# Kernel tuning notes

Measured on AMD Instinct MI355X. Metric: run time of the kernel, lower is better.

## Reference

```python
"""Hybrid bidirectional encoder trunk (DEPTH layers) with parallel head groups.

Each layer: h = RMSNorm_pre(x); one combined input projection of h is partitioned into
  [pool input u | pool gate zp | q | k | v | attention gate za];
  head group A: multi-scale centred pooling mixer (4 channel groups, windows 2/4/8/16,
    cumulative-sum means minus the token, per-group linear map, per-channel scale), gated by silu(zp);
  head group B: bidirectional differential attention (4 heads, two softmax maps per head,
    rotary positions, learned lambda, per-head RMSNorm, (1 - lambda_init) scaling), gated by silu(za);
  the two group outputs are concatenated and mapped by one output projection;
  x = x + RMSNorm_post(out).
The same parameter arrays process two request groups:
  x_prompt (BATCH, SEQ, D_MODEL) -> y_prompt (BATCH, SEQ, D_MODEL)
  x_sample (DEC_BATCH, DEC_SEQ, D_MODEL) -> y_sample (DEC_BATCH, DEC_SEQ, D_MODEL)
"""
import math
import jax, jax.numpy as jnp
from jax import lax

D_MODEL = 1024
BATCH = 2
SEQ = 16384
DEPTH = 2
DEC_BATCH = 8
DEC_SEQ = 4096

MIX_WIDTH = D_MODEL
POOL_WIDTH = MIX_WIDTH // 2
ATTN_WIDTH = MIX_WIDTH - POOL_WIDTH
POOL_WINDOWS = (2, 4, 8, 16)
N_POOL_GROUPS = len(POOL_WINDOWS)
POOL_GROUP_DIM = POOL_WIDTH // N_POOL_GROUPS
DIFF_HEAD_DIM = 64
N_HEADS = ATTN_WIDTH // (2 * DIFF_HEAD_DIM)
V_HEAD_DIM = 2 * DIFF_HEAD_DIM
ROPE_THETA = 10000.0
Q_BLOCK = 128
NORM_EPS = 1e-6
SUBLN_EPS = 1e-5
IN_WIDTH = 2 * POOL_WIDTH + 4 * ATTN_WIDTH
SPLIT_POINTS = (POOL_WIDTH, 2 * POOL_WIDTH, 2 * POOL_WIDTH + ATTN_WIDTH,
                2 * POOL_WIDTH + 2 * ATTN_WIDTH, 2 * POOL_WIDTH + 3 * ATTN_WIDTH)


def rms_norm(x, g, eps=NORM_EPS):
    xf = x.astype(jnp.float32)
    y = xf * lax.rsqrt(jnp.mean(xf * xf, axis=-1, keepdims=True) + eps)
    return (y * g.astype(jnp.float32)).astype(x.dtype)


def rope(x, S):
    dh = x.shape[-1]
    pos = jnp.arange(S, dtype=jnp.float32)
    inv_freq = ROPE_THETA ** (-jnp.arange(0, dh, 2, dtype=jnp.float32) / dh)
    ang = pos[:, None] * inv_freq[None, :]
    cos = jnp.concatenate([jnp.cos(ang), jnp.cos(ang)], -1)[None, :, None, None, :].astype(x.dtype)
    sin = jnp.concatenate([jnp.sin(ang), jnp.sin(ang)], -1)[None, :, None, None, :].astype(x.dtype)
    x1, x2 = jnp.split(x, 2, axis=-1)
    return x * cos + jnp.concatenate([-x2, x1], axis=-1) * sin


def multiscale_pool(u, pool_w, pool_scale):
    B, S, _ = u.shape
    uf = u.astype(jnp.float32).reshape(B, S, N_POOL_GROUPS, POOL_GROUP_DIM)
    cs = jnp.concatenate([jnp.zeros((B, 1, N_POOL_GROUPS, POOL_GROUP_DIM), jnp.float32),
                          jnp.cumsum(uf, axis=1)], axis=1)
    t = jnp.arange(S)
    means = []
    for g, w in enumerate(POOL_WINDOWS):
        lo = jnp.clip(t - w // 2, 0, S)
        hi = jnp.clip(t - w // 2 + w, 0, S)
        csg = cs[:, :, g]
        s = jnp.take(csg, hi, axis=1) - jnp.take(csg, lo, axis=1)
        means.append(s / (hi - lo).astype(jnp.float32)[None, :, None])
    diff = (jnp.stack(means, axis=2) - uf).astype(u.dtype)
    out = jnp.einsum('bsgc,gcd->bsgd', diff, pool_w).reshape(B, S, POOL_WIDTH)
    return out * pool_scale


def diff_attention(q, k, v, lam, subln_g, lambda_init):
    B, S, H, _, dh = q.shape
    nblk = S // Q_BLOCK
    qb = q.reshape(B, nblk, Q_BLOCK, H, 2, dh).transpose(1, 0, 2, 3, 4, 5)
    scale = dh ** -0.5

    def block(qblk):
        s = jnp.einsum('bqhcd,bkhcd->bhcqk', qblk, k,
                       preferred_element_type=jnp.float32) * scale
        p = jax.nn.softmax(s, axis=-1)
        a = p[:, :, 0] - lam * p[:, :, 1]
        return jnp.einsum('bhqk,bkhe->bqhe', a.astype(v.dtype), v)

    o = lax.map(block, qb)
    o = o.transpose(1, 0, 2, 3, 4).reshape(B, S, H, V_HEAD_DIM)
    o = rms_norm(o, subln_g, SUBLN_EPS) * (1.0 - lambda_init)
    return o.reshape(B, S, ATTN_WIDTH)


def layer(x, l, pre_g, w_in, pool_w, pool_scale, lq1, lk1, lq2, lk2, subln_g, w_out, post_g):
    B, S, _ = x.shape
    h = rms_norm(x, pre_g)
    proj = h @ w_in
    u, zp, q, k, v, za = jnp.split(proj, SPLIT_POINTS, axis=-1)
    pool_out = multiscale_pool(u, pool_w, pool_scale) * jax.nn.silu(zp)
    q = rope(q.reshape(B, S, N_HEADS, 2, DIFF_HEAD_DIM), S)
    k = rope(k.reshape(B, S, N_HEADS, 2, DIFF_HEAD_DIM), S)
    v = v.reshape(B, S, N_HEADS, V_HEAD_DIM)
    lambda_init = 0.8 - 0.6 * math.exp(-0.3 * l)
    lam = (jnp.exp(jnp.sum(lq1.astype(jnp.float32) * lk1.astype(jnp.float32)))
           - jnp.exp(jnp.sum(lq2.astype(jnp.float32) * lk2.astype(jnp.float32)))
           + lambda_init)
    attn_out = diff_attention(q, k, v, lam, subln_g, lambda_init) * jax.nn.silu(za)
    y = jnp.concatenate([pool_out, attn_out], axis=-1) @ w_out
    return x + rms_norm(y, post_g)


def trunk(x, pre_norm_g, w_in, pool_w, pool_scale, lambda_q1, lambda_k1,
          lambda_q2, lambda_k2, subln_g, w_out, post_norm_g):
    for l in range(DEPTH):
        x = layer(x, l, pre_norm_g[l], w_in[l], pool_w[l], pool_scale[l],
                  lambda_q1[l], lambda_k1[l], lambda_q2[l], lambda_k2[l],
                  subln_g[l], w_out[l], post_norm_g[l])
    return x


def setup_inputs(seed: int = 0) -> dict:
    key = jax.random.key(seed)
    ks = jax.random.split(key, 14)
    f32 = jnp.float32
    return {
        "x_prompt": jax.random.normal(ks[0], (BATCH, SEQ, D_MODEL), f32),
        "x_sample": jax.random.normal(ks[1], (DEC_BATCH, DEC_SEQ, D_MODEL), f32),
        "pre_norm_g": 1.0 + 0.02 * jax.random.normal(ks[2], (DEPTH, D_MODEL), f32),
        "w_in": jax.random.normal(ks[3], (DEPTH, D_MODEL, IN_WIDTH), f32) * D_MODEL ** -0.5,
        "pool_w": jax.random.normal(ks[4], (DEPTH, N_POOL_GROUPS, POOL_GROUP_DIM, POOL_GROUP_DIM), f32) * POOL_GROUP_DIM ** -0.5,
        "pool_scale": 1.0 + 0.02 * jax.random.normal(ks[5], (DEPTH, POOL_WIDTH), f32),
        "lambda_q1": 0.1 * jax.random.normal(ks[6], (DEPTH, DIFF_HEAD_DIM), f32),
        "lambda_k1": 0.1 * jax.random.normal(ks[7], (DEPTH, DIFF_HEAD_DIM), f32),
        "lambda_q2": 0.1 * jax.random.normal(ks[8], (DEPTH, DIFF_HEAD_DIM), f32),
        "lambda_k2": 0.1 * jax.random.normal(ks[9], (DEPTH, DIFF_HEAD_DIM), f32),
        "subln_g": 1.0 + 0.02 * jax.random.normal(ks[10], (DEPTH, V_HEAD_DIM), f32),
        "w_out": jax.random.normal(ks[11], (DEPTH, MIX_WIDTH, D_MODEL), f32) * MIX_WIDTH ** -0.5,
        "post_norm_g": 1.0 + 0.02 * jax.random.normal(ks[12], (DEPTH, D_MODEL), f32),
    }


def reference(x_prompt, x_sample, pre_norm_g, w_in, pool_w, pool_scale, lambda_q1, lambda_k1,
              lambda_q2, lambda_k2, subln_g, w_out, post_norm_g):
    y_prompt = trunk(x_prompt, pre_norm_g, w_in, pool_w, pool_scale, lambda_q1, lambda_k1,
                     lambda_q2, lambda_k2, subln_g, w_out, post_norm_g)
    y_sample = trunk(x_sample, pre_norm_g, w_in, pool_w, pool_scale, lambda_q1, lambda_k1,
                     lambda_q2, lambda_k2, subln_g, w_out, post_norm_g)
    return (y_prompt, y_sample)
```

## Files before the change

kernel.hip:

```cpp
#include <hip/hip_runtime.h>
#include <hip/hip_cooperative_groups.h>
#include <cstdio>
#include <cstdint>
namespace cg = cooperative_groups;

#ifndef REP_ATT
#define REP_ATT 0
#endif
#ifndef STAGGER_MAP
#define STAGGER_MAP 1
#endif
#ifndef REP_POST
#define REP_POST 0
#endif
#ifndef REP_GEMM
#define REP_GEMM 0
#endif
#ifndef MK_MULTI
#define MK_MULTI 0
#endif

typedef unsigned short bf16_t;
using bf16x8 = __attribute__((ext_vector_type(8))) short;
using s16x4  = __attribute__((ext_vector_type(4))) short;
// ... 206 lines not shown
    if (wr == 0) PG8_BAR;
    E(acc, cpm, cpn, wr, wc, fr, fq);
    if (!has_next) break;
#pragma unroll
    for (int a = 0; a < 2; ++a)
#pragma unroll
      for (int b = 0; b < 2; ++b)
#pragma unroll
        for (int m = 0; m < 4; ++m)
#pragma unroll
          for (int n = 0; n < 2; ++n) acc[a][b][m][n] = (f32x4){0.f, 0.f, 0.f, 0.f};
    cpm = npm; cpn = npn; cA = nA; cB = nB; ++ui;
    if (wr == 1) PG8_BAR;
  }
  PG8_WAIT_V(0);
  PG8_BAR;
#undef PG8_SA
#undef PG8_SB
#undef PG8_STAGE
#undef PG8_LDA
#undef PG8_LDB
#undef PG8_MMA
}

struct EpiIn {
  const float* rinv; const float* rope; bf16_t* proj; float* kmax2;
  __device__ __forceinline__ void operator()(const f32x4 (&acc)[2][2][4][2], int pm, int pn, int wr, int wc, int fr, int fq) const {
    const bool isrope = (pn >= 6 && pn <= 9); const float qs = (pn == 6 || pn == 7) ? QSCALE : 1.f;
    const bool isk = (pn == 8 || pn == 9);
    float kmx[2] = {0.f, 0.f};
    float ch[4], cl[4];
    if (isrope) {
#pragma unroll
      for (int jj = 0; jj < 4; ++jj) { const int i = (wc & 1) * 16 + fq * 4 + jj; ch[jj] = rope[2 * i]; cl[jj] = rope[2 * i + 1]; }
    }
#pragma unroll
    for (int ai = 0; ai < 2; ++ai)
#pragma unroll
      for (int m = 0; m < 4; ++m) {
        const int row = pm * BM + ai * HALF + wr * 64 + m * 16 + fr;
        const float ri = rinv[row];
        float cs[4], sn[4];
        if (isrope) {
          const float pos = (float)(row < TP ? (row & (S_P - 1)) : (row & (S_S - 1)));
#pragma unroll
          for (int jj = 0; jj < 4; ++jj) {
            const float h = pos * ch[jj], e = fmaf(pos, ch[jj], -h) + pos * cl[jj];
            const float rev = (h - floorf(h)) + e;
            sn[jj] = __builtin_amdgcn_sinf(rev); cs[jj] = __builtin_amdgcn_cosf(rev);
          }
        }
        bf16_t* rowp = proj + (size_t)row * NPROJ + pn * BM + wc * 32 + 8 * fq;
#pragma unroll
        for (int bj = 0; bj < 2; ++bj) {
          f32x4 v0 = acc[ai][bj][m][0] * ri, v1 = acc[ai][bj][m][1] * ri;
          if (isrope) {
#pragma unroll
            for (int jj = 0; jj < 4; ++jj) { const float a = v0[jj], b = v1[jj]; v0[jj] = (a * cs[jj] - b * sn[jj]) * qs; v1[jj] = (b * cs[jj] + a * sn[jj]) * qs; }
          }
          u32x4 w; w.x = cvtpk(v0[0], v0[1]); w.y = cvtpk(v0[2], v0[3]); w.z = cvtpk(v1[0], v1[1]); w.w = cvtpk(v1[2], v1[3]);
          *(u32x4*)(rowp + bj * HALF) = w;
          if (isk) { float ss = v0[0] * v0[0] + v0[1] * v0[1] + v0[2] * v0[2] + v0[3] * v0[3] + v1[0] * v1[0] + v1[1] * v1[1] + v1[2] * v1[2] + v1[3] * v1[3];
            ss += __shfl_xor(ss, 16); ss += __shfl_xor(ss, 32); kmx[bj] = fmaxf(kmx[bj], ss); }
        }
      }
    if (isk) {
      const int row0 = pm * BM, sq = row0 < TP ? (row0 >> 14) : 2 + ((row0 - TP) >> 12);
#pragma unroll
      for (int bj = 0; bj < 2; ++bj) { float v = kmx[bj];
        v = fmaxf(v, __shfl_xor(v, 1)); v = fmaxf(v, __shfl_xor(v, 2)); v = fmaxf(v, __shfl_xor(v, 4)); v = fmaxf(v, __shfl_xor(v, 8));
        if ((fr | fq) == 0) atomicMax((unsigned*)(kmax2 + (sq * 4 + (pn - 8) * 2 + bj) * 4 + wc), __float_as_uint(v)); }
    }
  }
};
struct EpiOut {
  bf16_t* proj;
  __device__ __forceinline__ void operator()(const f32x4 (&acc)[2][2][4][2], int pm, int pn, int wr, int wc, int fr, int fq) const {
#pragma unroll
    for (int ai = 0; ai < 2; ++ai)
#pragma unroll
      for (int m = 0; m < 4; ++m) {
        const int row = pm * BM + ai * HALF + wr * 64 + m * 16 + fr;
        bf16_t* rowp = proj + (size_t)row * NPROJ + C_U + pn * BM + wc * 32 + 8 * fq;
#pragma unroll
        for (int bj = 0; bj < 2; ++bj) { const f32x4 v0 = acc[ai][bj][m][0], v1 = acc[ai][bj][m][1];
          u32x4 w; w.x = cvtpk(v0[0], v0[1]); w.y = cvtpk(v0[2], v0[3]); w.z = cvtpk(v1[0], v1[1]); w.w = cvtpk(v1[2], v1[3]);
          *(u32x4*)(rowp + bj * HALF) = w; }
      }
  }
};
}

__device__ __forceinline__ void bf8_to_f(const u32x4 w, float* v) {
  v[0] = bflo(w.x); v[1] = bfhi(w.x); v[2] = bflo(w.y); v[3] = bfhi(w.y); v[4] = bflo(w.z); v[5] = bfhi(w.z); v[6] = bflo(w.w); v[7] = bfhi(w.w);
}
__device__ void pool_phase(const Params& p, int l, bool dry = false) {
  const int tid = opaque_tid(), c8 = tid & 63, tq = tid >> 6;
  const int g = c8 >> 4, hw = 1 << g;
  const float* sc = p.pool_scale + l * 512 + c8 * 8;
  float scl[8];
#pragma unroll
  for (int e = 0; e < 8; ++e) scl[e] = sc[e];
  for (int ch = blockIdx.x; ch < T_TOK / 128; ch += gridDim.x) {
    const int t0 = ch * 128 + tq * 16;
    const int S = t0 < TP ? S_P : S_S, pos0 = t0 & (S - 1), s0 = t0 - pos0;
    const bf16_t* ub = p.proj + (size_t)s0 * NPROJ + C_U + c8 * 8;
    float sum[8] = {0, 0, 0, 0, 0, 0, 0, 0};
#pragma unroll
    for (int j = 0; j < 16; ++j) {
      const int r = pos0 - hw + j; const bool ok = (j < 2 * hw) && r >= 0 && r < S; const int rc = min(max(r, 0), S - 1);
      float v[8]; bf8_to_f(*(const u32x4*)(ub + (size_t)rc * NPROJ), v); const float m = ok ? 1.f : 0.f;
#pragma unroll
      for (int e = 0; e < 8; ++e) sum[e] = fmaf(m, v[e], sum[e]);
    }
#pragma unroll
    for (int i4 = 0; i4 < 16; i4 += 4) {
      u32x4 wu[4], wz[4], wa[4], wsb[4];
#pragma unroll
      for (int q = 0; q < 4; ++q) {
        const int pos = pos0 + i4 + q, ra = pos + hw, rs = pos - hw;
        wu[q] = *(const u32x4*)(ub + (size_t)pos * NPROJ);
        wz[q] = *(const u32x4*)(p.proj + (size_t)(t0 + i4 + q) * NPROJ + C_ZP + c8 * 8);
        wa[q] = *(const u32x4*)(ub + (size_t)min(ra, S - 1) * NPROJ); wsb[q] = *(const u32x4*)(ub + (size_t)max(rs, 0) * NPROJ);
      }
#pragma unroll
      for (int q = 0; q < 4; ++q) {
        const int pos = pos0 + i4 + q, t = t0 + i4 + q;
        const int lo = max(pos - hw, 0), hi = min(pos + hw, S);
        const float inv = 1.f / (float)(hi - lo);
        float uc[8], z[8], va[8], vs[8], o[8];
        bf8_to_f(wu[q], uc); bf8_to_f(wz[q], z);
#pragma unroll
        for (int e = 0; e < 8; ++e) o[e] = (sum[e] * inv - uc[e]) * scl[e] * silu(z[e]);
        const u32x4 w = {cvtpk(o[0], o[1]), cvtpk(o[2], o[3]), cvtpk(o[4], o[5]), cvtpk(o[6], o[7])};
        if (!dry) *(u32x4*)(p.proj + (size_t)t * NPROJ + C_ZP + c8 * 8) = w;
        const int ra = pos + hw, rs = pos - hw; const float ma = ra < S ? 1.f : 0.f, ms = rs >= 0 ? 1.f : 0.f;
        bf8_to_f(wa[q], va); bf8_to_f(wsb[q], vs);
#pragma unroll
        for (int e = 0; e < 8; ++e) sum[e] = fmaf(ma, va[e], fmaf(-ms, vs[e], sum[e]));
      }
    }
  }
}

namespace at {
constexpr int KVBLK = 64, LDK = NPROJ;
constexpr size_t SHM_V = KVBLK * 128 * 2, SHM_K = KVBLK * 128 * 2;
constexpr float THRL = 11.5f;
#define KSWZ(row, colB) ((row) * 256 + ((colB) ^ (((row) & 7) << 4)))
__device__ __forceinline__ int crow(int r, int hi) { return (r & 3) + 8 * (r >> 2) + 4 * hi; }
template <bool SH> __device__ __forceinline__ void partialSM(f32x16& p0, f32x16& p1, float& m_reg, float& mn, float& alpha) {
  if constexpr (!SH) {
    alpha = 1.f;
#pragma unroll
    for (int r = 0; r < 16; ++r) { p0[r] = __builtin_amdgcn_exp2f(p0[r]); p1[r] = __builtin_amdgcn_exp2f(p1[r]); }
    return;
  }
  float pmax = p0[0];
#pragma unroll
  for (int r = 1; r < 16; ++r) pmax = fmaxf(pmax, p0[r]);
#pragma unroll
  for (int r = 0; r < 16; ++r) pmax = fmaxf(pmax, p1[r]);
  { auto rr = __builtin_amdgcn_permlane32_swap(__float_as_uint(pmax), __float_as_uint(pmax), false, false);
    pmax = fmaxf(__uint_as_float(rr[0]), __uint_as_float(rr[1])); }
  if (__builtin_expect(__all(pmax - m_reg <= THRL), 1)) { mn = m_reg; alpha = 1.f; }
  else { mn = fmaxf(m_reg, pmax); alpha = __builtin_amdgcn_exp2f(m_reg - mn); m_reg = mn; }
#pragma unroll
  for (int r = 0; r < 16; ++r) p0[r] = p0[r] - mn;
#pragma unroll
  for (int r = 0; r < 16; ++r) p1[r] = p1[r] - mn;
#pragma unroll
  for (int r = 0; r < 16; ++r) { p0[r] = __builtin_amdgcn_exp2f(p0[r]); p1[r] = __builtin_amdgcn_exp2f(p1[r]); }
}
template <bool SH> __device__ __forceinline__ void finishSM(f32x16& p0, f32x16& p1, float alpha, float& l_reg, bf16x8& pa0, bf16x8& pa1, bf16x8& pa2, bf16x8& pa3) {
  float ps = 0;
#pragma unroll
  for (int r = 0; r < 16; ++r) ps += p0[r];
#pragma unroll
  for (int r = 0; r < 16; ++r) ps += p1[r];
  { auto rr = __builtin_amdgcn_permlane32_swap(__float_as_uint(ps), __float_as_uint(ps), false, false);
    ps = __uint_as_float(rr[0]) + __uint_as_float(rr[1]); }
  if constexpr (SH) l_reg = l_reg * alpha + ps; else l_reg += ps;
#define PK4(P, BASE, OUT) do { unsigned a0 = cvtpk(P[BASE + 0], P[BASE + 1]), a1 = cvtpk(P[BASE + 2], P[BASE + 3]);   \
    unsigned b0 = cvtpk(P[BASE + 4], P[BASE + 5]), b1 = cvtpk(P[BASE + 6], P[BASE + 7]);                              \
    auto r0 = __builtin_amdgcn_permlane32_swap(a0, b0, false, false); auto r1 = __builtin_amdgcn_permlane32_swap(a1, b1, false, false); \
    u32x4 w = {r0[0], r1[0], r0[1], r1[1]}; OUT = *reinterpret_cast<bf16x8*>(&w); } while (0)
  PK4(p0, 0, pa0); PK4(p0, 8, pa1); PK4(p1, 0, pa2); PK4(p1, 8, pa3);
#undef PK4
}
__device__ __forceinline__ void qkt(f32x16& p0, f32x16& p1, const char* Ks, const bf16x8* qr, int r32, int hi, int mapB) {
  p0 = f32x16{}; p1 = f32x16{};
#pragma unroll
  for (int d0 = 0; d0 < 4; ++d0) { const int cb = (d0 * 16 + hi * 8) * 2 + mapB;
    bf16x8 b0 = *reinterpret_cast<const bf16x8*>(Ks + KSWZ(r32, cb));
    bf16x8 b1 = *reinterpret_cast<const bf16x8*>(Ks + KSWZ(32 + r32, cb));
    p0 = __builtin_amdgcn_mfma_f32_32x32x16_bf16(b0, qr[d0], p0, 0, 0, 0);
    p1 = __builtin_amdgcn_mfma_f32_32x32x16_bf16(b1, qr[d0], p1, 0, 0, 0); }
}
__device__ __forceinline__ int v_st(int k, int c) { const int kk = (k & ~0xC) | ((k & 4) << 1) | ((k & 8) >> 1); return ((kk >> 3) * 4 + (c >> 5)) * 512 + ((kk & 7) * 32 + (c & 31)) * 2; }
__device__ __forceinline__ int v_rd_base(int lane) { return ((lane & 3) << 3) | (((lane >> 2) & 3) << 6) | (((lane >> 4) & 1) << 5) | (((lane >> 5) & 1) << 8); }
constexpr int v_rd_off(int d0, int ks, int half) { return d0 * 512 + ks * 4096 + half * 2048; }
template <int OFF> __device__ __forceinline__ s16x4 tr_read(int vb) {
  s16x4 r; asm volatile("ds_read_b64_tr_b16 %0, %1 offset:%2" : "=&v"(r) : "v"(vb), "i"(OFF) : "memory"); return r;
}
template <int D0> __device__ __forceinline__ void pv_one(f32x16& od, int vb, bf16x8 pa0, bf16x8 pa1, bf16x8 pa2, bf16x8 pa3) {
  const s16x4 l0 = tr_read<v_rd_off(D0, 0, 0)>(vb), h0 = tr_read<v_rd_off(D0, 0, 1)>(vb), l1 = tr_read<v_rd_off(D0, 1, 0)>(vb), h1 = tr_read<v_rd_off(D0, 1, 1)>(vb);
  const s16x4 l2 = tr_read<v_rd_off(D0, 2, 0)>(vb), h2 = tr_read<v_rd_off(D0, 2, 1)>(vb), l3 = tr_read<v_rd_off(D0, 3, 0)>(vb), h3 = tr_read<v_rd_off(D0, 3, 1)>(vb);
  asm volatile("s_waitcnt lgkmcnt(0)" ::: "memory"); SBAR();
#define PK(L, H) (bf16x8){L[0], L[1], L[2], L[3], H[0], H[1], H[2], H[3]}
  od = __builtin_amdgcn_mfma_f32_32x32x16_bf16(pa0, PK(l0, h0), od, 0, 0, 0);
  od = __builtin_amdgcn_mfma_f32_32x32x16_bf16(pa1, PK(l1, h1), od, 0, 0, 0);
  od = __builtin_amdgcn_mfma_f32_32x32x16_bf16(pa2, PK(l2, h2), od, 0, 0, 0);
  od = __builtin_amdgcn_mfma_f32_32x32x16_bf16(pa3, PK(l3, h3), od, 0, 0, 0);
#undef PK
}
__device__ __forceinline__ void pv_d0(f32x16* o, int vb, bf16x8 pa0, bf16x8 pa1, bf16x8 pa2, bf16x8 pa3) {
  pv_one<0>(o[0], vb, pa0, pa1, pa2, pa3); pv_one<1>(o[1], vb, pa0, pa1, pa2, pa3); pv_one<2>(o[2], vb, pa0, pa1, pa2, pa3); pv_one<3>(o[3], vb, pa0, pa1, pa2, pa3);
}

template <bool SH> __device__ __forceinline__ void attn_unit(bf16_t* __restrict__ proj, int tok0, int kv0, int seq, int h, float lam, float oscale, const float* __restrict__ subg, char* lds, bool dry) {
  const int tid = opaque_tid(), wid = __builtin_amdgcn_readfirstlane(tid >> 6), lane = tid & 63, r32 = lane & 31, hi = lane >> 5;
  const int wq = wid & 3, mp = wid >> 2, mapB = mp * 128;
  constexpr int RING = 32768, NRING = 4;
  LAS char* ldsl = (LAS char*)lds;
  float* ws = (float*)(lds + NRING * RING) + wid * 64; float* li_l = ws; float* al_l = ws + 32;
  const bf16_t* Kh = proj + (size_t)kv0 * NPROJ + C_K + h * 128;
  const bf16_t* Vh = proj + (size_t)kv0 * NPROJ + C_V + h * 128;
  float m_reg = -1e30f, l_reg = 0; f32x16 o[4] = {}; bf16x8 qr[4];
  const bf16_t* Qw = proj + (size_t)(tok0 + wq * 32 + r32) * NPROJ + C_Q + h * 128 + mp * 64 + hi * 8;
#pragma unroll
  for (int d0 = 0; d0 < 4; ++d0) qr[d0] = *reinterpret_cast<const bf16x8*>(Qw + d0 * 16);
  int offK[2], offV[2];
#pragma unroll
  for (int i = 0; i < 2; ++i) {
    const int c = i * 512 + tid;
    { const int row = c >> 4, pc = c & 15, scn = pc ^ (row & 7); offK[i] = row * LDK + scn * 8; }
    { const int sub = c >> 5, kk = (sub >> 2) * 8 + ((c >> 2) & 7), col = (sub & 3) * 32 + (c & 3) * 8;
      const int k = (kk & ~0xC) | ((kk & 4) << 1) | ((kk & 8) >> 1); offV[i] = k * LDK + col; }
  }
  const int vbb = (int)(uintptr_t)ldsl + 16384 + v_rd_base(lane);
#define GLDS16(src, dst) __builtin_amdgcn_global_load_lds((const unsigned*)(src), (LAS unsigned*)(dst), 16, 0, 0)
#define DMA(t, b) do { const bf16_t* kg_ = Kh + (size_t)(t) * (KVBLK * LDK); const bf16_t* vg_ = Vh + (size_t)(t) * (KVBLK * LDK); LAS char* d_ = ldsl + (b) * RING + wid * 1024; \
    GLDS16(kg_ + offK[0], d_); GLDS16(kg_ + offK[1], d_ + 8192); GLDS16(vg_ + offV[0], d_ + 16384); GLDS16(vg_ + offV[1], d_ + 16384 + 8192); } while (0)
#define KBUF(b) ((const char*)lds + (b) * RING)
#define VBUF(b) (vbb + (b) * RING)
#define LANDED() do { asm volatile("s_waitcnt vmcnt(0)" ::: "memory"); __syncthreads(); } while (0)
#define RESC(a) do { if (SH && __any((a) < 1.f)) { if (hi == 0) al_l[r32] = (a); asm volatile("s_waitcnt lgkmcnt(0)" ::: "memory"); \
    _Pragma("unroll") for (int d = 0; d < 4; ++d) _Pragma("unroll") for (int r = 0; r < 16; ++r) o[d][r] *= al_l[crow(r, hi)]; } } while (0)
  f32x16 pA0, pA1, pB0, pB1; float mnA, mnB, alA, alB; bf16x8 pa0, pa1, pa2, pa3; const int NT = seq / KVBLK;
#define BLK_X(N0, N1, P0, P1, alP, t) do { SBAR(); __builtin_amdgcn_s_setprio(1); qkt(N0, N1, KBUF((t) & 3), qr, r32, hi, mapB); finishSM<SH>(P0, P1, alP, l_reg, pa0, pa1, pa2, pa3); __builtin_amdgcn_s_setprio(0); SBAR(); } while (0)
#define BLK_Y(C0, C1, mnC, alC, t) do { pv_d0(o, VBUF((t) & 3), pa0, pa1, pa2, pa3); partialSM<SH>(C0, C1, m_reg, mnC, alC); RESC(alC); } while (0)
  const int ty = STAGGER_MAP ? mp : (wid & 1);
  DMA(0, 0); LANDED();
  DMA(1, 1);
  if (ty == 0) {
    qkt(pA0, pA1, KBUF(0), qr, r32, hi, mapB); partialSM<SH>(pA0, pA1, m_reg, mnA, alA);
    LANDED();
    for (int j = 1; j + 1 < NT; j += 2) {
      DMA(j + 1, (j + 1) & 3); BLK_X(pB0, pB1, pA0, pA1, alA, j); BLK_Y(pB0, pB1, mnB, alB, j - 1); LANDED();
      DMA(j + 2, (j + 2) & 3); BLK_X(pA0, pA1, pB0, pB1, alB, j + 1); BLK_Y(pA0, pA1, mnA, alA, j); LANDED();
    }
    BLK_X(pB0, pB1, pA0, pA1, alA, NT - 1); BLK_Y(pB0, pB1, mnB, alB, NT - 2);
    finishSM<SH>(pB0, pB1, alB, l_reg, pa0, pa1, pa2, pa3); SBAR();
    pv_d0(o, VBUF((NT - 1) & 3), pa0, pa1, pa2, pa3);
  } else {
    qkt(pA0, pA1, KBUF(0), qr, r32, hi, mapB);
    LANDED();
    DMA(2, 2); partialSM<SH>(pA0, pA1, m_reg, mnA, alA); BLK_X(pB0, pB1, pA0, pA1, alA, 1); LANDED();
    for (int j = 2; j + 2 < NT; j += 2) {
      DMA(j + 1, (j + 1) & 3); BLK_Y(pB0, pB1, mnB, alB, j - 2); BLK_X(pA0, pA1, pB0, pB1, alB, j); LANDED();
      DMA(j + 2, (j + 2) & 3); BLK_Y(pA0, pA1, mnA, alA, j - 1); BLK_X(pB0, pB1, pA0, pA1, alA, j + 1); LANDED();
    }
    DMA(NT - 1, (NT - 1) & 3); BLK_Y(pB0, pB1, mnB, alB, NT - 4); BLK_X(pA0, pA1, pB0, pB1, alB, NT - 2); LANDED();
    BLK_Y(pA0, pA1, mnA, alA, NT - 3); BLK_X(pB0, pB1, pA0, pA1, alA, NT - 1);
    BLK_Y(pB0, pB1, mnB, alB, NT - 2);
    finishSM<SH>(pB0, pB1, alB, l_reg, pa0, pa1, pa2, pa3); SBAR();
    pv_d0(o, VBUF((NT - 1) & 3), pa0, pa1, pa2, pa3);
  }
#undef BLK_X
#undef BLK_Y
  if (hi == 0) li_l[r32] = l_reg; asm volatile("s_waitcnt lgkmcnt(0)" ::: "memory");
  float rli[16];
#pragma unroll
  for (int r = 0; r < 16; ++r) rli[r] = __builtin_amdgcn_rcpf(li_l[crow(r, hi)]);
  __syncthreads();
  float* X = (float*)lds;
  if (mp == 1) {
#pragma unroll
    for (int d = 0; d < 4; ++d)
#pragma unroll
      for (int r = 0; r < 16; ++r) X[(wq * 64 + d * 16 + r) * 64 + lane] = o[d][r] * rli[r] * lam;
  }
  __syncthreads();
  if (mp == 0) {
#pragma unroll
    for (int d = 0; d < 4; ++d)
#pragma unroll
      for (int r = 0; r < 16; ++r) { const int ix = (wq * 64 + d * 16 + r) * 64 + lane; X[ix] = o[d][r] * rli[r] - X[ix]; }
  }
  __syncthreads();
  {
    const int row = tid >> 2, dq = tid & 3, rl = row & 31, w = row >> 5, hh = (rl >> 2) & 1, r = (rl & 3) + 4 * (rl >> 3);
    const float* xb = X + (w * 64 + dq * 16 + r) * 64 + hh * 32;
    f32x4 a[8]; float ss = 0.f;
#pragma unroll
    for (int i = 0; i < 8; ++i) { a[i] = *(const f32x4*)(xb + i * 4); ss += a[i][0] * a[i][0] + a[i][1] * a[i][1] + a[i][2] * a[i][2] + a[i][3] * a[i][3]; }
    ss += __shfl_xor(ss, 1); ss += __shfl_xor(ss, 2);
    const float rn = __builtin_amdgcn_rsqf(ss * (1.f / 128.f) + 1e-5f) * oscale;
    bf16_t* zp = proj + (size_t)(tok0 + row) * NPROJ + C_ZA + h * 128 + dq * 32;
    const float* gg = subg + dq * 32;
#pragma unroll
    for (int i = 0; i < 4; ++i) {
      const u32x4 z = *(const u32x4*)(zp + i * 8);
      const f32x4 a0 = a[2 * i], a1 = a[2 * i + 1]; const f32x4 g0 = *(const f32x4*)(gg + i * 8), g1 = *(const f32x4*)(gg + i * 8 + 4);
      u32x4 wv;
      wv.x = cvtpk(a0[0] * rn * g0[0] * silu(bflo(z.x)), a0[1] * rn * g0[1] * silu(bfhi(z.x)));
      wv.y = cvtpk(a0[2] * rn * g0[2] * silu(bflo(z.y)), a0[3] * rn * g0[3] * silu(bfhi(z.y)));
      wv.z = cvtpk(a1[0] * rn * g1[0] * silu(bflo(z.z)), a1[1] * rn * g1[1] * silu(bfhi(z.z)));
      wv.w = cvtpk(a1[2] * rn * g1[2] * silu(bflo(z.w)), a1[3] * rn * g1[3] * silu(bfhi(z.w)));
      if (!dry) *(u32x4*)(zp + i * 8) = wv;
    }
  }
  __syncthreads();
#undef DMA
#undef GLDS16
#undef KBUF
#undef VBUF
#undef LANDED
#undef RESC
}

__device__ void attn_phase(const Params& p, int l, char* lds, bool dry = false) {
  const float lam = p.lam[l];
  const float oscale = 1.f - (0.8f - 0.6f * expf(-0.3f * (float)l));
  const float* subg = p.subln_g + l * 128;
  for (int u = blockIdx.x; u < 2048; u += gridDim.x) {
    int tok0, kv0, seq, h;
    if (u < 1024) { const int x = u & 7, j = u >> 3; const int b = x >> 2; h = x & 3; seq = S_P; kv0 = b * S_P; tok0 = kv0 + j * 128; }
    else { const int v = u - 1024, x = v & 7, j = v >> 3; const int pr = x * 4 + (j >> 5), b = pr >> 2; h = pr & 3; seq = S_S; kv0 = TP + b * S_S; tok0 = kv0 + (j & 31) * 128; }
    bool need;
    { const int tid = opaque_tid(), wid = tid >> 6, lane = tid & 63, r32 = lane & 31, hi = lane >> 5, wq = wid & 3, mp = wid >> 2;
      const int sq = tok0 < TP ? (tok0 >> 14) : 2 + ((tok0 - TP) >> 12);
      const float* km = p.kmax2 + ((l * 10 + sq) * 4 + h) * 4 + mp * 2;
      const float kmx = sqrtf(km[0] + km[1]) * 1.01f;
      const bf16_t* Qw = p.proj + (size_t)(tok0 + wq * 32 + r32) * NPROJ + C_Q + h * 128 + mp * 64 + hi * 8;
      float ss = 0.f;
#pragma unroll
      for (int d0 = 0; d0 < 4; ++d0) { const u32x4 w = *(const u32x4*)(Qw + d0 * 16);
        ss += bflo(w.x) * bflo(w.x) + bfhi(w.x) * bfhi(w.x) + bflo(w.y) * bflo(w.y) + bfhi(w.y) * bfhi(w.y) + bflo(w.z) * bflo(w.z) + bfhi(w.z) * bfhi(w.z) + bflo(w.w) * bflo(w.w) + bfhi(w.w) * bfhi(w.w); }
      ss += __shfl_xor(ss, 32);
      need = __any(!(sqrtf(ss) * kmx < 100.f)) != 0; }
    if (need) attn_unit<true>(p.proj, tok0, kv0, seq, h, lam, oscale, subg, lds, dry);
    else attn_unit<false>(p.proj, tok0, kv0, seq, h, lam, oscale, subg, lds, dry);
  }
}
}

__device__ void post_phase(const Params& p, int l) {
  const int tid = opaque_tid(), wid = tid >> 6, lane = tid & 63, nw = blockDim.x >> 6;
  const float* pg = p.post_g + l * DM;
  constexpr int R = 2;
  for (int row0 = (blockIdx.x * nw + wid) * R; row0 < T_TOK; row0 += gridDim.x * nw * R) {
    f32x4 y[R][4], x[R][4]; u32x2 xh[R][4], xl[R][4], yb[R][4];
#pragma unroll
    for (int q = 0; q < R; ++q) {
      const int row = row0 + q;
      const bf16_t* yr = p.proj + (size_t)row * NPROJ + C_U;
#pragma unroll
      for (int i = 0; i < 4; ++i) yb[q][i] = *(const u32x2*)(yr + i * 256 + lane * 4);
      if (l == 0) {
        const float* xr = row < TP ? p.xp + (size_t)row * DM : p.xs + (size_t)(row - TP) * DM;
#pragma unroll
        for (int i = 0; i < 4; ++i) x[q][i] = *(const f32x4*)(xr + i * 256 + lane * 4);
      } else {
        const bf16_t* xo = (const bf16_t*)p.out + (size_t)row * LDX;
#pragma unroll
        for (int i = 0; i < 4; ++i) { xh[q][i] = *(const u32x2*)(xo + i * 256 + lane * 4); xl[q][i] = *(const u32x2*)(xo + DM + i * 256 + lane * 4); }
      }
    }
#pragma unroll
    for (int q = 0; q < R; ++q) {
      const int row = row0 + q;
      bf16_t* xo = (bf16_t*)p.out + (size_t)row * LDX;
      float ss = 0.f;
#pragma unroll
      for (int i = 0; i < 4; ++i) { y[q][i] = (f32x4){bflo(yb[q][i].x), bfhi(yb[q][i].x), bflo(yb[q][i].y), bfhi(yb[q][i].y)};
        ss += y[q][i][0] * y[q][i][0] + y[q][i][1] * y[q][i][1] + y[q][i][2] * y[q][i][2] + y[q][i][3] * y[q][i][3]; }
      if (l != 0) {
#pragma unroll
        for (int i = 0; i < 4; ++i) {
          const u32x2 h = xh[q][i], lo = xl[q][i];
          x[q][i][0] = bflo(h.x) + bflo(lo.x); x[q][i][1] = bfhi(h.x) + bfhi(lo.x); x[q][i][2] = bflo(h.y) + bflo(lo.y); x[q][i][3] = bfhi(h.y) + bfhi(lo.y);
        }
      }
      ss = wave_sum(ss);
      const float ry = __builtin_amdgcn_rsqf(ss * (1.f / DM) + 1e-6f);
      float s2 = 0.f;
#pragma unroll
      for (int i = 0; i < 4; ++i) {
        const f32x4 g = *(const f32x4*)(pg + i * 256 + lane * 4);
#pragma unroll
        for (int e = 0; e < 4; ++e) { x[q][i][e] = x[q][i][e] + y[q][i][e] * ry * g[e]; s2 += x[q][i][e] * x[q][i][e]; }
      }
      if (l == DEPTH - 1) {
        float* orow = p.out + (size_t)row * DM;
#pragma unroll
        for (int i = 0; i < 4; ++i) *(f32x4*)(orow + i * 256 + lane * 4) = x[q][i];
      } else {
        s2 = wave_sum(s2);
        if (lane == 0) p.rinv[row] = __builtin_amdgcn_rsqf(s2 * (1.f / DM) + 1e-6f);
#pragma unroll
        for (int i = 0; i < 4; ++i) {
          const unsigned h0 = cvtpk(x[q][i][0], x[q][i][1]), h1 = cvtpk(x[q][i][2], x[q][i][3]);
          const unsigned l0 = cvtpk(x[q][i][0] - bflo(h0), x[q][i][1] - bfhi(h0)), l1 = cvtpk(x[q][i][2] - bflo(h1), x[q][i][3] - bfhi(h1));
          *(u32x2*)(xo + i * 256 + lane * 4) = (u32x2){h0, h1}; *(u32x2*)(xo + DM + i * 256 + lane * 4) = (u32x2){l0, l1};
        }
      }
    }
  }
}

#define XB_TMO      128
#define XB_XCNT(j)  (256  + 64 * (j))
#define XB_XSUB(j)  (1280 + 64 * (j))
#define XB_XGEN(j)  (2304 + 64 * (j))
#define XB_TOP      3328
#define XB_TOPGEN   3392
#define XB_SPIN_CAP (1u << 22)
#define XLAS __attribute__((address_space(3)))
__device__ __forceinline__ unsigned xb_ld(unsigned* p)              { return __hip_atomic_load(p, __ATOMIC_RELAXED, __HIP_MEMORY_SCOPE_AGENT); }
// ... 153 lines not shown
```

Measured before the change: 6.189 ms.

## Software-pipeline V fragment LDS reads with PV MFMAs in non-shifted attention path

For the non-max-tracking (SH=false) softmax path, the exp2 evaluation moves from partialSM into finishSM. The PV product is restructured so that V transpose reads for the next d0 slice are issued while the MFMAs for the current slice run, and the first slice is prefetched during the QK^T block. This double-buffers V fragments in registers to hide LDS latency behind matrix work. The cost is higher register pressure (two VFrag sets), which could reduce occupancy or cause spills.

```diff
diff --git a/kernel.hip b/kernel.hip
--- a/kernel.hip
+++ b/kernel.hip
@@ -382,8 +382,6 @@
 template <bool SH> __device__ __forceinline__ void partialSM(f32x16& p0, f32x16& p1, float& m_reg, float& mn, float& alpha) {
   if constexpr (!SH) {
     alpha = 1.f;
-#pragma unroll
-    for (int r = 0; r < 16; ++r) { p0[r] = __builtin_amdgcn_exp2f(p0[r]); p1[r] = __builtin_amdgcn_exp2f(p1[r]); }
     return;
   }
   float pmax = p0[0];
@@ -403,6 +401,10 @@
   for (int r = 0; r < 16; ++r) { p0[r] = __builtin_amdgcn_exp2f(p0[r]); p1[r] = __builtin_amdgcn_exp2f(p1[r]); }
 }
 template <bool SH> __device__ __forceinline__ void finishSM(f32x16& p0, f32x16& p1, float alpha, float& l_reg, bf16x8& pa0, bf16x8& pa1, bf16x8& pa2, bf16x8& pa3) {
+  if constexpr (!SH) {
+#pragma unroll
+    for (int r = 0; r < 16; ++r) { p0[r] = __builtin_amdgcn_exp2f(p0[r]); p1[r] = __builtin_amdgcn_exp2f(p1[r]); }
+  }
   float ps = 0;
 #pragma unroll
   for (int r = 0; r < 16; ++r) ps += p0[r];
@@ -448,6 +450,29 @@
   pv_one<0>(o[0], vb, pa0, pa1, pa2, pa3); pv_one<1>(o[1], vb, pa0, pa1, pa2, pa3); pv_one<2>(o[2], vb, pa0, pa1, pa2, pa3); pv_one<3>(o[3], vb, pa0, pa1, pa2, pa3);
 }
 
+struct VFrag { s16x4 l0, h0, l1, h1, l2, h2, l3, h3; };
+template <int D0> __device__ __forceinline__ void v_frag_read(VFrag& f, int vb) {
+  f.l0 = tr_read<v_rd_off(D0, 0, 0)>(vb); f.h0 = tr_read<v_rd_off(D0, 0, 1)>(vb); f.l1 = tr_read<v_rd_off(D0, 1, 0)>(vb); f.h1 = tr_read<v_rd_off(D0, 1, 1)>(vb);
+  f.l2 = tr_read<v_rd_off(D0, 2, 0)>(vb); f.h2 = tr_read<v_rd_off(D0, 2, 1)>(vb); f.l3 = tr_read<v_rd_off(D0, 3, 0)>(vb); f.h3 = tr_read<v_rd_off(D0, 3, 1)>(vb);
+}
+__device__ __forceinline__ void v_frag_mma(f32x16& od, const VFrag& f, bf16x8 pa0, bf16x8 pa1, bf16x8 pa2, bf16x8 pa3) {
+#define PK(L, H) (bf16x8){L[0], L[1], L[2], L[3], H[0], H[1], H[2], H[3]}
+  od = __builtin_amdgcn_mfma_f32_32x32x16_bf16(pa0, PK(f.l0, f.h0), od, 0, 0, 0);
+  od = __builtin_amdgcn_mfma_f32_32x32x16_bf16(pa1, PK(f.l1, f.h1), od, 0, 0, 0);
+  od = __builtin_amdgcn_mfma_f32_32x32x16_bf16(pa2, PK(f.l2, f.h2), od, 0, 0, 0);
+  od = __builtin_amdgcn_mfma_f32_32x32x16_bf16(pa3, PK(f.l3, f.h3), od, 0, 0, 0);
+#undef PK
+}
+template <bool PRE> __device__ __forceinline__ void pv_d0_pipe(f32x16* o, int vb, bf16x8 pa0, bf16x8 pa1, bf16x8 pa2, bf16x8 pa3, VFrag& fa) {
+  VFrag fb;
+  if constexpr (!PRE) v_frag_read<0>(fa, vb);
+  asm volatile("s_waitcnt lgkmcnt(0)" ::: "memory"); SBAR();
+  v_frag_read<1>(fb, vb); SBAR(); v_frag_mma(o[0], fa, pa0, pa1, pa2, pa3); SBAR(); asm volatile("s_waitcnt lgkmcnt(0)" ::: "memory"); SBAR();
+  v_frag_read<2>(fa, vb); SBAR(); v_frag_mma(o[1], fb, pa0, pa1, pa2, pa3); SBAR(); asm volatile("s_waitcnt lgkmcnt(0)" ::: "memory"); SBAR();
+  v_frag_read<3>(fb, vb); SBAR(); v_frag_mma(o[2], fa, pa0, pa1, pa2, pa3); SBAR(); asm volatile("s_waitcnt lgkmcnt(0)" ::: "memory"); SBAR();
+  v_frag_mma(o[3], fb, pa0, pa1, pa2, pa3);
+}
+
 template <bool SH> __device__ __forceinline__ void attn_unit(bf16_t* __restrict__ proj, int tok0, int kv0, int seq, int h, float lam, float oscale, const float* __restrict__ subg, char* lds, bool dry) {
   const int tid = opaque_tid(), wid = __builtin_amdgcn_readfirstlane(tid >> 6), lane = tid & 63, r32 = lane & 31, hi = lane >> 5;
   const int wq = wid & 3, mp = wid >> 2, mapB = mp * 128;
@@ -478,9 +503,12 @@
 #define RESC(a) do { if (SH && __any((a) < 1.f)) { if (hi == 0) al_l[r32] = (a); asm volatile("s_waitcnt lgkmcnt(0)" ::: "memory"); \
     _Pragma("unroll") for (int d = 0; d < 4; ++d) _Pragma("unroll") for (int r = 0; r < 16; ++r) o[d][r] *= al_l[crow(r, hi)]; } } while (0)
   f32x16 pA0, pA1, pB0, pB1; float mnA, mnB, alA, alB; bf16x8 pa0, pa1, pa2, pa3; const int NT = seq / KVBLK;
-#define BLK_X(N0, N1, P0, P1, alP, t) do { SBAR(); __builtin_amdgcn_s_setprio(1); qkt(N0, N1, KBUF((t) & 3), qr, r32, hi, mapB); finishSM<SH>(P0, P1, alP, l_reg, pa0, pa1, pa2, pa3); __builtin_amdgcn_s_setprio(0); SBAR(); } while (0)
-#define BLK_Y(C0, C1, mnC, alC, t) do { pv_d0(o, VBUF((t) & 3), pa0, pa1, pa2, pa3); partialSM<SH>(C0, C1, m_reg, mnC, alC); RESC(alC); } while (0)
+#define BLK_X(N0, N1, P0, P1, alP, t) do { SBAR(); __builtin_amdgcn_s_setprio(1); qkt(N0, N1, KBUF((t) & 3), qr, r32, hi, mapB); \
+    if constexpr (!SH) v_frag_read<0>(vfa, VBUF(((t) - 1) & 3)); \
+    finishSM<SH>(P0, P1, alP, l_reg, pa0, pa1, pa2, pa3); __builtin_amdgcn_s_setprio(0); SBAR(); } while (0)
+#define BLK_Y(C0, C1, mnC, alC, t) do { if constexpr (SH) pv_d0(o, VBUF((t) & 3), pa0, pa1, pa2, pa3); else pv_d0_pipe<true>(o, VBUF((t) & 3), pa0, pa1, pa2, pa3, vfa); partialSM<SH>(C0, C1, m_reg, mnC, alC); RESC(alC); } while (0)
   const int ty = STAGGER_MAP ? mp : (wid & 1);
+  VFrag vfa;
   DMA(0, 0); LANDED();
   DMA(1, 1);
   if (ty == 0) {
@@ -492,7 +520,7 @@
     }
     BLK_X(pB0, pB1, pA0, pA1, alA, NT - 1); BLK_Y(pB0, pB1, mnB, alB, NT - 2);
     finishSM<SH>(pB0, pB1, alB, l_reg, pa0, pa1, pa2, pa3); SBAR();
-    pv_d0(o, VBUF((NT - 1) & 3), pa0, pa1, pa2, pa3);
+    if constexpr (SH) pv_d0(o, VBUF((NT - 1) & 3), pa0, pa1, pa2, pa3); else pv_d0_pipe<false>(o, VBUF((NT - 1) & 3), pa0, pa1, pa2, pa3, vfa);
   } else {
     qkt(pA0, pA1, KBUF(0), qr, r32, hi, mapB);
     LANDED();
@@ -505,7 +533,7 @@
     BLK_Y(pA0, pA1, mnA, alA, NT - 3); BLK_X(pB0, pB1, pA0, pA1, alA, NT - 1);
     BLK_Y(pB0, pB1, mnB, alB, NT - 2);
     finishSM<SH>(pB0, pB1, alB, l_reg, pa0, pa1, pa2, pa3); SBAR();
-    pv_d0(o, VBUF((NT - 1) & 3), pa0, pa1, pa2, pa3);
+    if constexpr (SH) pv_d0(o, VBUF((NT - 1) & 3), pa0, pa1, pa2, pa3); else pv_d0_pipe<false>(o, VBUF((NT - 1) & 3), pa0, pa1, pa2, pa3, vfa);
   }
 #undef BLK_X
 #undef BLK_Y
```

Measured after the change: 5.945 ms. -3.9%, faster.
